# Optimization experiments

Measured on AMD Instinct MI355X. Metric: run time of the kernel, lower is better.

The kernel has to match this reference:

```python
"""Hybrid decoder layer with parallel head groups (Hymba-style integration).

One layer = pre-RMSNorm -> ONE combined input projection whose columns are
partitioned between two head groups that read the same normalised input:
  group A: differential attention (4 heads, two softmax maps per head, learned lambda,
           per-head RMSNorm, full-head rotary theta=10000), SiLU-gated;
  group B: multi-head latent attention (8 heads, low-rank compressed q and kv,
           decoupled shared rotary key), SiLU-gated;
concatenated over head groups -> ONE output projection -> residual add ->
per-layer embedding p[i] projected to D_MODEL, gated by sigmoid of the residual,
added -> final RMSNorm.

Inputs:  x (BATCH, SEQ, D_MODEL) f32, p (DEPTH, BATCH, SEQ, 256) f32,
         positions (BATCH, SEQ) int32, plus per-layer weights stacked over DEPTH.
Output:  (BATCH, SEQ, D_MODEL).
"""
import math
import jax, jax.numpy as jnp
from jax import lax
import numpy as np

D_MODEL = 1024
BATCH = 8
SEQ = 4096
DEPTH = 1

PLE_DIM = 256
ROPE_THETA = 10000.0
RMS_EPS = 1e-6
Q_BLOCK = 128

D_MIX = D_MODEL
DIFF_WIDTH = D_MIX // 2
DIFF_HEADS = 4
DIFF_HD = DIFF_WIDTH // (2 * DIFF_HEADS)
MLA_WIDTH = D_MIX - DIFF_WIDTH
MLA_HEADS = 8
MLA_NOPE = 64
MLA_ROPE = 32
MLA_V = MLA_WIDTH // MLA_HEADS
MLA_Q_LORA = 384
MLA_KV_LORA = 128
SPLIT_SIZES = (DIFF_WIDTH, DIFF_WIDTH, DIFF_WIDTH, DIFF_WIDTH,
               MLA_Q_LORA, MLA_KV_LORA, MLA_ROPE, MLA_WIDTH)
D_IN = sum(SPLIT_SIZES)


def rms_norm(x, g):
    xf = x.astype(jnp.float32)
    y = xf * lax.rsqrt(jnp.mean(xf * xf, axis=-1, keepdims=True) + RMS_EPS)
    return (y * g.astype(jnp.float32)).astype(x.dtype)


def rope(x, pos):
    d = x.shape[-1]
    inv = ROPE_THETA ** (-jnp.arange(0, d, 2, dtype=jnp.float32) / d)
    ang = pos.astype(jnp.float32)[..., None] * inv
    cos = jnp.cos(ang)[:, :, None, :]
    sin = jnp.sin(ang)[:, :, None, :]
    xf = x.astype(jnp.float32)
    x1, x2 = xf[..., : d // 2], xf[..., d // 2:]
    return jnp.concatenate([x1 * cos - x2 * sin, x2 * cos + x1 * sin], axis=-1).astype(x.dtype)


def to_blocks(t):
    b, s = t.shape[:2]
    return t.reshape(b, s // Q_BLOCK, Q_BLOCK, *t.shape[2:]).swapaxes(0, 1)


def from_blocks(t):
    nb, b, blk = t.shape[:3]
    return t.swapaxes(0, 1).reshape(b, nb * blk, *t.shape[3:])


def causal_probs(scores, start, seq):
    q_idx = start + jnp.arange(Q_BLOCK)
    k_idx = jnp.arange(seq)
    mask = k_idx[None, :] <= q_idx[:, None]
    return jax.nn.softmax(jnp.where(mask, scores, -jnp.inf), axis=-1)


def diff_attention(q, k, v, lam, pos):
    b, s, h, _, d = q.shape
    q = rope(q.reshape(b, s, 2 * h, d), pos).reshape(b, s, h, 2, d)
    k = rope(k.reshape(b, s, 2 * h, d), pos).reshape(b, s, h, 2, d)
    scale = d ** -0.5

    def block(args):
        qb, start = args
        sc = jnp.einsum('bqhmd,bkhmd->mbhqk', qb, k).astype(jnp.float32) * scale
        pr = causal_probs(sc, start, s)
        a = pr[0] - lam * pr[1]
        return jnp.einsum('bhqk,bkhe->bqhe', a.astype(v.dtype), v)

    starts = jnp.arange(s // Q_BLOCK) * Q_BLOCK
    return from_blocks(lax.map(block, (to_blocks(q), starts)))


def mla_attention(q_nope, q_rope, k_nope, k_rope, v):
    s = q_nope.shape[1]
    scale = (MLA_NOPE + MLA_ROPE) ** -0.5

    def block(args):
        qn, qr, start = args
        sc = (jnp.einsum('bqhd,bkhd->bhqk', qn, k_nope)
              + jnp.einsum('bqhr,bkr->bhqk', qr, k_rope)).astype(jnp.float32) * scale
        pr = causal_probs(sc, start, s)
        return jnp.einsum('bhqk,bkhd->bqhd', pr.astype(v.dtype), v)

    starts = jnp.arange(s // Q_BLOCK) * Q_BLOCK
    return from_blocks(lax.map(block, (to_blocks(q_nope), to_blocks(q_rope), starts)))


def setup_inputs(seed: int = 0) -> dict:
    key = jax.random.key(seed)
    ks = jax.random.split(key, 16)
    nrm = jax.random.normal
    f32 = jnp.float32
    x = nrm(ks[0], (BATCH, SEQ, D_MODEL), f32)
    p = nrm(ks[1], (DEPTH, BATCH, SEQ, PLE_DIM), f32)
    offset = jax.random.randint(ks[2], (BATCH, 1), 0, 1024, dtype=jnp.int32)
    positions = (offset + jnp.arange(SEQ, dtype=jnp.int32)[None, :]).astype(jnp.int32)
    norm_g = 1.0 + 0.02 * nrm(ks[3], (DEPTH, D_MODEL), f32)
    w_in = nrm(ks[4], (DEPTH, D_MODEL, D_IN), f32) * D_MODEL ** -0.5
    diff_lambda = 0.1 * nrm(ks[5], (DEPTH, 4, DIFF_HD), f32)
    diff_subln_g = 1.0 + 0.02 * nrm(ks[6], (DEPTH, 2 * DIFF_HD), f32)
    mla_q_norm_g = 1.0 + 0.02 * nrm(ks[7], (DEPTH, MLA_Q_LORA), f32)
    w_uq = nrm(ks[8], (DEPTH, MLA_Q_LORA, MLA_HEADS * (MLA_NOPE + MLA_ROPE)), f32) * MLA_Q_LORA ** -0.5
    mla_kv_norm_g = 1.0 + 0.02 * nrm(ks[9], (DEPTH, MLA_KV_LORA), f32)
    w_ukv = nrm(ks[10], (DEPTH, MLA_KV_LORA, MLA_HEADS * (MLA_NOPE + MLA_V)), f32) * MLA_KV_LORA ** -0.5
    w_out = nrm(ks[11], (DEPTH, D_MIX, D_MODEL), f32) * D_MIX ** -0.5
    w_ple = nrm(ks[12], (DEPTH, PLE_DIM, D_MODEL), f32) * PLE_DIM ** -0.5
    w_ple_gate = nrm(ks[13], (DEPTH, D_MODEL, D_MODEL), f32) * D_MODEL ** -0.5
    final_norm_g = 1.0 + 0.02 * nrm(ks[14], (D_MODEL,), f32)
    return {"x": x, "p": p, "positions": positions, "norm_g": norm_g, "w_in": w_in,
            "diff_lambda": diff_lambda, "diff_subln_g": diff_subln_g,
            "mla_q_norm_g": mla_q_norm_g, "w_uq": w_uq, "mla_kv_norm_g": mla_kv_norm_g,
            "w_ukv": w_ukv, "w_out": w_out, "w_ple": w_ple, "w_ple_gate": w_ple_gate,
            "final_norm_g": final_norm_g}


def reference(x, p, positions, norm_g, w_in, diff_lambda, diff_subln_g, mla_q_norm_g, w_uq,
              mla_kv_norm_g, w_ukv, w_out, w_ple, w_ple_gate, final_norm_g):
    b, s, _ = x.shape
    offsets = [int(o) for o in np.cumsum(SPLIT_SIZES)[:-1]]
    h = x
    for i in range(DEPTH):
        n = rms_norm(h, norm_g[i])
        proj = n @ w_in[i]
        dq, dk, dv, dgate, cq, ckv, kr, mgate = jnp.split(proj, offsets, axis=-1)

        lq1, lk1, lq2, lk2 = diff_lambda[i].astype(jnp.float32)
        lam_init = 0.8 - 0.6 * math.exp(-0.3 * i)
        lam = jnp.exp(jnp.sum(lq1 * lk1)) - jnp.exp(jnp.sum(lq2 * lk2)) + lam_init
        od = diff_attention(dq.reshape(b, s, DIFF_HEADS, 2, DIFF_HD),
                            dk.reshape(b, s, DIFF_HEADS, 2, DIFF_HD),
                            dv.reshape(b, s, DIFF_HEADS, 2 * DIFF_HD), lam, positions)
        od = rms_norm(od, diff_subln_g[i]) * (1.0 - lam_init)
        od = od.reshape(b, s, DIFF_WIDTH) * jax.nn.silu(dgate)

        q = (rms_norm(cq, mla_q_norm_g[i]) @ w_uq[i]).reshape(b, s, MLA_HEADS, MLA_NOPE + MLA_ROPE)
        q_nope = q[..., :MLA_NOPE]
        q_rope = rope(q[..., MLA_NOPE:], positions)
        kv = (rms_norm(ckv, mla_kv_norm_g[i]) @ w_ukv[i]).reshape(b, s, MLA_HEADS, MLA_NOPE + MLA_V)
        k_nope, v = kv[..., :MLA_NOPE], kv[..., MLA_NOPE:]
        k_rope = rope(kr[:, :, None, :], positions)[:, :, 0, :]
        om = mla_attention(q_nope, q_rope, k_nope, k_rope, v).reshape(b, s, MLA_WIDTH)
        om = om * jax.nn.silu(mgate)

        h = h + jnp.concatenate([od, om], axis=-1) @ w_out[i]

        h = h + (p[i] @ w_ple[i]) * jax.nn.sigmoid(h @ w_ple_gate[i])
    return rms_norm(h, final_norm_g)
```

## Files before the change

### kernel.hip

```cpp
#include <hip/hip_runtime.h>
#include <hip/hip_cooperative_groups.h>
#include <cstdio>
#include <cstdint>

namespace cg = cooperative_groups;
typedef unsigned short bf16_t;

constexpr int BATCH = 8, SEQ = 4096, T = BATCH * SEQ, DM = 1024, DIN = 3104, PLE_DIM = 256;
constexpr int OFF_DQ = 0, OFF_DK = 512, OFF_DV = 1024, OFF_DG = 1536, OFF_CQ = 2048, OFF_CKV = 2432, OFF_KR = 2560, OFF_MG = 2592;
constexpr int QLORA = 384, KVLORA = 128, CQP = 512;
constexpr float RMS_EPS = 1e-6f;
constexpr float LOG2E = 1.4426950408889634f;
constexpr float C2D = 0.125f * LOG2E;
constexpr float C2M = 0.10206207261596575f * LOG2E;
constexpr float LAM_INIT = 0.2f;
constexpr int NT = 512;

constexpr size_t MiB = 1u << 20;
constexpr size_t WS_CTL = 0;
constexpr size_t WS_MISC = 1 * MiB;
constexpr size_t WS_SSQQ = 1 * MiB + 65536, WS_SSQKV = WS_SSQQ + 131072, WS_SSQF = WS_SSQKV + 131072;
constexpr size_t WS_CSA = 2 * MiB, WS_CSB = 10 * MiB;
constexpr size_t WS_WIN = 14 * MiB, WS_WPLE = 21 * MiB, WS_WUQ = 22 * MiB, WS_WUKV = 23 * MiB, WS_WOUT = 24 * MiB, WS_WG = 26 * MiB;
constexpr size_t WS_PB = 28 * MiB, WS_CQ = 44 * MiB  , WS_XN = 76 * MiB, WS_OD = WS_XN;
constexpr size_t WS_QD = 140 * MiB, WS_KD = 172 * MiB, WS_PLE = WS_QD, WS_VD = 204 * MiB, WS_G = 236 * MiB, WS_HB = WS_G;
constexpr size_t WS_QM = 300 * MiB, WS_KM = 348 * MiB, WS_VM = 396 * MiB, WS_YCAT = 428 * MiB, WS_END = 492 * MiB;

struct Params {
    const float* x; const float* p; const int* pos; const float* norm_g; const float* w_in; const float* diff_lambda;
    const float* subln_g; const float* qn_g; const float* w_uq; const float* kvn_g; const float* w_ukv; const float* w_out;
    const float* w_ple; const float* w_gate; const float* final_g; float* out; unsigned char* ws;
};

__device__ __forceinline__ unsigned f2bf(float f) { unsigned u = __float_as_uint(f); return (u + 0x7fffu + ((u >> 16) & 1u)) >> 16; }
__device__ __forceinline__ float bf2f(bf16_t h) { return __uint_as_float(((unsigned)h) << 16); }
__device__ __forceinline__ float wave_sum(float v) {
#pragma unroll
    for (int o = 1; o < 64; o <<= 1) v += __shfl_xor(v, o);
    return v;
}
__device__ __forceinline__ int tid_op() { int t = threadIdx.x; asm volatile("" : "+v"(t)); return t; }
__device__ __forceinline__ int sgpr_op(int v) { asm volatile("" : "+s"(v)); return v; }
__device__ __forceinline__ float silu_f(float v) { return v / (1.f + __expf(-v)); }
__device__ __forceinline__ float sigmoid_f(float v) { return 1.f / (1.f + __expf(-v)); }

__device__ __forceinline__ void phase0(const Params& P, int bid, int nb) {
    bid = sgpr_op(bid); nb = sgpr_op(nb);
    const int tid = tid_op(), lane = tid & 63, wave = tid >> 6;
    const int gw = bid * (NT / 64) + wave, ngw = nb * (NT / 64);
    const int gt = bid * NT + tid, ngt = nb * NT;
    bf16_t* XN = (bf16_t*)(P.ws + WS_XN);
    for (int t = gw; t < T; t += ngw) {
        const float4* xr = (const float4*)(P.x + (size_t)t * DM);
        float4 v[4]; float s = 0.f;
#pragma unroll
        for (int j = 0; j < 4; ++j) { v[j] = xr[lane + 64 * j]; s += v[j].x * v[j].x + v[j].y * v[j].y + v[j].z * v[j].z + v[j].w * v[j].w; }
        s = wave_sum(s);
        const float rstd = 1.0f / sqrtf(s * (1.f / DM) + RMS_EPS);
#pragma unroll
        for (int j = 0; j < 4; ++j) {
            const float4 g = ((const float4*)P.norm_g)[lane + 64 * j];
            uint2 o; o.x = f2bf(v[j].x * rstd * g.x) | (f2bf(v[j].y * rstd * g.y) << 16); o.y = f2bf(v[j].z * rstd * g.z) | (f2bf(v[j].w * rstd * g.w) << 16);
            ((uint2*)(XN + (size_t)t * DM))[lane + 64 * j] = o;
        }
    }
    bf16_t* PB = (bf16_t*)(P.ws + WS_PB);
    for (int i = gt; i < T * PLE_DIM / 4; i += ngt) {
        const float4 v = ((const float4*)P.p)[i];
        uint2 o; o.x = f2bf(v.x) | (f2bf(v.y) << 16); o.y = f2bf(v.z) | (f2bf(v.w) << 16);
        ((uint2*)PB)[i] = o;
    }
    float2* CSA = (float2*)(P.ws + WS_CSA); float2* CSB = (float2*)(P.ws + WS_CSB);
    for (int i = gt; i < T * 32; i += ngt) {
        const int t = i >> 5, k = i & 31;
        const double inv = pow(10000.0, -(double)k / 32.0);
        const double ang = (double)P.pos[t] * inv;
        double sn, cs; sincos(ang, &sn, &cs);
        CSA[i] = make_float2((float)cs, (float)sn);
    }
    for (int i = gt; i < T * 16; i += ngt) {
        const int t = i >> 4, k = i & 15;
        const double inv = pow(10000.0, -(double)k / 16.0);
        const double ang = (double)P.pos[t] * inv;
        double sn, cs; sincos(ang, &sn, &cs);
        CSB[i] = make_float2((float)cs, (float)sn);
    }
    float* ssq = (float*)(P.ws + WS_SSQQ);
    for (int i = gt; i < 3 * T; i += ngt) ssq[i] = 0.f;
    if (bid == 0 && tid == 0) {
        float s1 = 0.f, s2 = 0.f;
        for (int i = 0; i < 64; ++i) { s1 += P.diff_lambda[i] * P.diff_lambda[64 + i]; s2 += P.diff_lambda[128 + i] * P.diff_lambda[192 + i]; }
        ((float*)(P.ws + WS_MISC))[0] = expf(s1) - expf(s2) + LAM_INIT;
    }
}

constexpr int NG_SMEM_FLOATS = 16 * 129 + 16 * 65 + 128 * 65;
__device__ __forceinline__ void ngemm_tile(const bf16_t* A, int lda, int row0, const float* W, int ldw, int col0, int ncol, int K, const float* kscale, float* smem) {
    float* As = smem; float* Bs = smem + 16 * 129; float* Cs = Bs + 16 * 65;
    const int tid = tid_op(), ty = tid >> 4, tx = tid & 15;
    float acc[4][4];
#pragma unroll
    for (int i = 0; i < 4; ++i)
#pragma unroll
        for (int j = 0; j < 4; ++j) acc[i][j] = 0.f;
#pragma unroll 1
    for (int k0 = 0; k0 < K; k0 += 16) {
        __syncthreads();
#pragma unroll
        for (int i = 0; i < 4; ++i) { const int idx = tid + i * NT, r = idx >> 4, kk = idx & 15; As[kk * 129 + r] = bf2f(A[(size_t)(row0 + r) * lda + k0 + kk]); }
#pragma unroll
        for (int i = 0; i < 2; ++i) { const int idx = tid + i * NT, kk = idx >> 6, c = idx & 63;
            float w = 0.f; if (c < ncol) { w = W[(size_t)(k0 + kk) * ldw + col0 + c]; if (kscale) w *= kscale[k0 + kk]; }
            Bs[kk * 65 + c] = w; }
        __syncthreads();
#pragma unroll
        for (int kk = 0; kk < 16; ++kk) {
            float a[4], b[4];
#pragma unroll
            for (int i = 0; i < 4; ++i) a[i] = As[kk * 129 + ty * 4 + i];
#pragma unroll
            for (int j = 0; j < 4; ++j) b[j] = Bs[kk * 65 + tx * 4 + j];
#pragma unroll
            for (int i = 0; i < 4; ++i)
#pragma unroll
                for (int j = 0; j < 4; ++j) acc[i][j] += a[i] * b[j];
        }
    }
    __syncthreads();
#pragma unroll
    for (int i = 0; i < 4; ++i)
#pragma unroll
        for (int j = 0; j < 4; ++j) Cs[(ty * 4 + i) * 65 + tx * 4 + j] = acc[i][j];
    __syncthreads();
}

__device__ __forceinline__ void phase1_naive(const Params& P, int bid, int nb, float* smem) {
    bid = sgpr_op(bid); nb = sgpr_op(nb);
    const int tid = tid_op();
// ... 850 lines not shown
    const unsigned lds0 = (unsigned)(uintptr_t)lds;
    const int q0 = qb * 256, NTL = (q0 + 256) / 64;
    const bf16_t* ksrc[NKI]; unsigned kdst[NKI]; const bf16_t* vsrc[NVI]; unsigned vdst[NVI];
#pragma unroll
    for (int i = 0; i < NKI; ++i) { const int c = (wid + 8 * i < Gm::NKCH) ? wid + 8 * i : wid; ksrc[i] = Kh + (size_t)lane * DQK + c * 8; kdst[i] = lds0 + Gm::K_OFF + c * 1024; }
#pragma unroll
    for (int i = 0; i < NVI; ++i) { const int pi = wid + 8 * i, dblk = pi >> 2, kq = pi & 3; vsrc[i] = Vh + (size_t)(16 * kq + (lane >> 2)) * VP + dblk * 32 + (lane & 3) * 8; vdst[i] = lds0 + Gm::V_OFF + pi * 1024; }
#define DMA_K(t, so) do { _Pragma("unroll") for (int i_ = 0; i_ < NKI; ++i_) glds16(ksrc[i_] + (size_t)(t) * 64 * DQK, (unsigned)__builtin_amdgcn_readfirstlane(kdst[i_] + (so) * KSLOT)); } while (0)
#define DMA_V(t, so) do { _Pragma("unroll") for (int i_ = 0; i_ < NVI; ++i_) glds16(vsrc[i_] + (size_t)(t) * 64 * VP, (unsigned)__builtin_amdgcn_readfirstlane(vdst[i_] + (so) * VSLOT)); } while (0)
    DMA_K(0, 0); DMA_V(0, 0); DMA_K(1, 1);
    float m_reg = -1e30f, l_reg = 0.f; bf16x8 qr[NKS];
#pragma unroll
    for (int d = 0; d < NCB; ++d) o[d] = f32x16{};
    { const bf16_t* Qw = Qh + (size_t)(q0 + wid * 32 + r32) * DQK + hi * 8;
#pragma unroll
      for (int d0 = 0; d0 < NKS; ++d0) qr[d0] = *(const bf16x8*)(Qw + d0 * 16); }
    LAS const unsigned char* kp0 = lds + Gm::K_OFF + hi * 1024 + r32 * 16;
    const int vb0 = (int)lds0 + Gm::V_OFF + ((lane >> 4) & 1) * 32 + (lane & 3) * 8 + (4 * hi + ((lane & 15) >> 2)) * 64;
    const int qrel = wid * 32 + r32;
#define RESC(a) do { if (__any((a) < 1.f)) { if (hi == 0) al_l[r32] = (a); asm volatile("s_waitcnt lgkmcnt(0)" ::: "memory"); \
    _Pragma("unroll") for (int d_ = 0; d_ < NCB; ++d_) _Pragma("unroll") for (int r_ = 0; r_ < 16; ++r_) o[d_][r_] *= al_l[crow(r_, hi)]; } } while (0)
#define CMASK(P0, P1, t) do { const int jb_ = (t) - (NTL - 4); if (jb_ >= 0) cmask(P0, P1, jb_, qrel, hi); } while (0)
    int sp = 2, sc = 0, sn = 1;
#define ROT() do { const int t_ = sp; sp = sc; sc = sn; sn = t_; } while (0)
    f32x16 pA0, pA1, pB0, pB1; float alA, alB; bf16x8 pa0, pa1, pa2, pa3;
    asm volatile("s_waitcnt vmcnt(0)" ::: "memory"); __builtin_amdgcn_s_barrier();
    DMA_K(2, sp); DMA_V(1, sn);
    qkt<NKS>(pA0, pA1, kp0 + sc * KSLOT, qr); CMASK(pA0, pA1, 0); partialSM(pA0, pA1, m_reg, alA);
    WAIT_BAR(3); ROT();
#define STEP(C0, C1, alC, P0, P1, alP, t) do { \
    if ((t) + 2 < NTL) DMA_K((t) + 2, sp); if ((t) + 1 < NTL) DMA_V((t) + 1, sn); \
    SBAR(); qkt<NKS>(C0, C1, kp0 + sc * KSLOT, qr); \
    finishSM(P0, P1, alP, l_reg, pa0, pa1, pa2, pa3); SBAR(); \
    pv_all<NCB>(o, vb0 + sp * VSLOT, pa0, pa1, pa2, pa3); CMASK(C0, C1, t); partialSM(C0, C1, m_reg, alC); \
    RESC(alC); \
    if ((t) + 2 < NTL) { WAIT_BAR(3); } else if ((t) + 1 < NTL) { if (NVI == 2) { WAIT_BAR(2); } else { WAIT_BAR(1); } } else { WAIT_BAR(0); } \
    ROT(); } while (0)
#pragma unroll 1
    for (int t = 1; t + 1 < NTL; t += 2) { STEP(pB0, pB1, alB, pA0, pA1, alA, t); STEP(pA0, pA1, alA, pB0, pB1, alB, t + 1); }
    STEP(pB0, pB1, alB, pA0, pA1, alA, NTL - 1);
    finishSM(pB0, pB1, alB, l_reg, pa0, pa1, pa2, pa3); SBAR();
    pv_all<NCB>(o, vb0 + sp * VSLOT, pa0, pa1, pa2, pa3);
    if (hi == 0) li_l[r32] = l_reg; asm volatile("s_waitcnt lgkmcnt(0)" ::: "memory");
#pragma unroll
    for (int r = 0; r < 16; ++r) rli[r] = __builtin_amdgcn_rcpf(li_l[crow(r, hi)]);
    WAIT_BAR(0);
#undef DMA_K
#undef DMA_V
#undef RESC
#undef CMASK
#undef ROT
#undef STEP
}
template <int DV, bool GATED>
__device__ __forceinline__ void store_rows(LAS const bf16_t* stg, bf16_t* out, const bf16_t* gate, int pitch, int lane) {
    constexpr int CPR = DV / 8;
#pragma unroll
    for (int i = 0; i < (32 * CPR) / 64; ++i) { const int id = i * 64 + lane, row = id / CPR, ch = id % CPR; const u32x4 v = *(LAS const u32x4*)(stg + row * DV + ch * 8);
        if constexpr (!GATED) { *(u32x4*)(out + (size_t)row * pitch + ch * 8) = v; }
        else { const u32x4 g = *(const u32x4*)(gate + (size_t)row * pitch + ch * 8); u32x4 w;
            w.x = cvtpk(__uint_as_float(v.x << 16) * __uint_as_float(g.x << 16), __uint_as_float(v.x & 0xffff0000u) * __uint_as_float(g.x & 0xffff0000u));
            w.y = cvtpk(__uint_as_float(v.y << 16) * __uint_as_float(g.y << 16), __uint_as_float(v.y & 0xffff0000u) * __uint_as_float(g.y & 0xffff0000u));
            w.z = cvtpk(__uint_as_float(v.z << 16) * __uint_as_float(g.z << 16), __uint_as_float(v.z & 0xffff0000u) * __uint_as_float(g.z & 0xffff0000u));
            w.w = cvtpk(__uint_as_float(v.w << 16) * __uint_as_float(g.w << 16), __uint_as_float(v.w & 0xffff0000u) * __uint_as_float(g.w & 0xffff0000u));
            *(u32x4*)(out + (size_t)row * pitch + ch * 8) = w; } }
}
__device__ __forceinline__ void mla_unit(const bf16_t* Qh, const bf16_t* Kh, const bf16_t* Vh, int qb, bf16_t* YC, const bf16_t* G, LAS unsigned char* lds) {
    typedef Geo<96, 64> Gm; f32x16 o[2]; float rli[16];
    attn_pass<96, 64, 64>(Qh, Kh, Vh, qb, lds, o, rli);
    const int tid = tid_op(), lane = tid & 63, r32 = lane & 31, hi = lane >> 5; const int wid = __builtin_amdgcn_readfirstlane(tid >> 6);
    LAS bf16_t* stg = (LAS bf16_t*)(lds + Gm::STG_OFF + wid * 4096);
#pragma unroll
    for (int r = 0; r < 16; ++r) { const int orow = crow(r, hi);
#pragma unroll
        for (int d0 = 0; d0 < 2; ++d0) stg[orow * 64 + d0 * 32 + r32] = (bf16_t)f2bf(o[d0][r] * rli[r]); }
    asm volatile("s_waitcnt lgkmcnt(0)" ::: "memory");
    const size_t ro = (size_t)(qb * 256 + wid * 32) * 1024;
    store_rows<64, true>(stg, YC + ro, G + ro, 1024, lane);
    asm volatile("s_waitcnt lgkmcnt(0)" ::: "memory");
    __syncthreads();
}
__device__ __forceinline__ void diff_unit(const bf16_t* Q0, const bf16_t* K0, const bf16_t* Vh, int qb, bf16_t* YC, const bf16_t* G, const float* subln_g, float lam, LAS unsigned char* lds) {
    typedef Geo<64, 128> Gm; f32x16 o[4]; float rli[16];
    const int tid = tid_op(), lane = tid & 63, r32 = lane & 31, hi = lane >> 5; const int wid = __builtin_amdgcn_readfirstlane(tid >> 6);
    LAS unsigned* park = (LAS unsigned*)(lds + Gm::STG_OFF + wid * 8192);
    attn_pass<64, 128, 128>(Q0, K0, Vh, qb, lds, o, rli);
#pragma unroll
    for (int r = 0; r < 16; r += 2)
#pragma unroll
        for (int d0 = 0; d0 < 4; ++d0) park[((r >> 1) * 4 + d0) * 64 + lane] = cvtpk(o[d0][r] * rli[r], o[d0][r + 1] * rli[r + 1]);
    attn_pass<64, 128, 128>(Q0 + (size_t)SEQ * 64, K0 + (size_t)SEQ * 64, Vh, qb, lds, o, rli);
    asm volatile("s_waitcnt lgkmcnt(0)" ::: "memory");
    float ss[16];
#pragma unroll
    for (int r = 0; r < 16; r += 2) { float s0 = 0.f, s1 = 0.f;
#pragma unroll
        for (int d0 = 0; d0 < 4; ++d0) { const unsigned w = park[((r >> 1) * 4 + d0) * 64 + lane];
            const float a = __uint_as_float(w << 16) - lam * (o[d0][r] * rli[r]), b = __uint_as_float(w & 0xffff0000u) - lam * (o[d0][r + 1] * rli[r + 1]);
            o[d0][r] = a; o[d0][r + 1] = b; s0 += a * a; s1 += b * b; }
        ss[r] = s0; ss[r + 1] = s1; }
#pragma unroll
    for (int r = 0; r < 16; ++r) { float v = ss[r];
        v += __shfl_xor(v, 1); v += __shfl_xor(v, 2); v += __shfl_xor(v, 4); v += __shfl_xor(v, 8); v += __shfl_xor(v, 16);
        ss[r] = __builtin_amdgcn_rsqf(v * (1.f / 128.f) + RMS_EPS) * (1.f - LAM_INIT); }
    float gcol[4];
#pragma unroll
    for (int d0 = 0; d0 < 4; ++d0) gcol[d0] = subln_g[d0 * 32 + r32];
    asm volatile("s_waitcnt lgkmcnt(0)" ::: "memory");
    LAS bf16_t* stg = (LAS bf16_t*)park;
#pragma unroll
    for (int r = 0; r < 16; ++r) { const int orow = crow(r, hi);
#pragma unroll
        for (int d0 = 0; d0 < 4; ++d0) stg[orow * 128 + d0 * 32 + r32] = (bf16_t)f2bf(o[d0][r] * ss[r] * gcol[d0]); }
    asm volatile("s_waitcnt lgkmcnt(0)" ::: "memory");
    const size_t ro = (size_t)(qb * 256 + wid * 32) * 1024;
    store_rows<128, true>(stg, YC + ro, G + ro, 1024, lane);
    asm volatile("s_waitcnt lgkmcnt(0)" ::: "memory");
    __syncthreads();
}
#undef SBAR
#undef WAIT_BAR
}

__device__ __forceinline__ void phase2_v2(const Params& P, LAS unsigned char* lds) {
    const bf16_t* QD = (const bf16_t*)(P.ws + WS_QD); const bf16_t* KD = (const bf16_t*)(P.ws + WS_KD); const bf16_t* VD = (const bf16_t*)(P.ws + WS_VD);
    const bf16_t* QM = (const bf16_t*)(P.ws + WS_QM); const bf16_t* KM = (const bf16_t*)(P.ws + WS_KM); const bf16_t* VM = (const bf16_t*)(P.ws + WS_VM);
    const bf16_t* G = (const bf16_t*)(P.ws + WS_G); bf16_t* YC = (bf16_t*)(P.ws + WS_YCAT);
    const float lam = ((const float*)(P.ws + WS_MISC))[0];
    const int Gn = (int)gridDim.x, bx = (int)blockIdx.x, vcu = (Gn % 8 == 0) ? (bx % 8) * (Gn / 8) + bx / 8 : bx;
#pragma unroll 1
    for (int it = vcu; it < 256 + 512; it += Gn) {
        if (it < 256) {
            const int bh4 = it >> 3, sidx = it & 7, b = bh4 >> 2, h = bh4 & 3;
#pragma unroll 1
            for (int half = 0; half < 2; ++half) { const int qb = half == 0 ? 15 - sidx : sidx;
                att2::diff_unit(QD + (size_t)(b * 8 + 2 * h) * SEQ * 64, KD + (size_t)(b * 8 + 2 * h) * SEQ * 64, VD + (size_t)(b * 4 + h) * SEQ * 128, qb,
                                YC + (size_t)b * SEQ * 1024 + h * 128, G + (size_t)b * SEQ * 1024 + h * 128, P.subln_g, lam, lds); }
        } else {
            const int rem = it - 256, bh = rem >> 3, sidx = rem & 7, b = bh >> 3, hh = bh & 7;
#pragma unroll 1
            for (int half = 0; half < 2; ++half) { const int qb = half == 0 ? 15 - sidx : sidx;
                att2::mla_unit(QM + (size_t)bh * SEQ * 96, KM + (size_t)bh * SEQ * 96, VM + (size_t)bh * SEQ * 64, qb, YC + (size_t)b * SEQ * 1024 + 512 + hh * 64, G + (size_t)b * SEQ * 1024 + 512 + hh * 64, lds); }
        }
    }
// ... 58 lines not shown
    }
    nloc = mine > 0u ? mine : 1u; nx = cnt > 0u ? cnt : 1u;
}

__device__ __forceinline__ void xcd_barrier(const XcdBarrier& b) {
    asm volatile("s_waitcnt vmcnt(0)" ::: "memory");
    __syncthreads();
    if (threadIdx.x == 0) {
        unsigned* bar = b.bar;
        __builtin_amdgcn_s_waitcnt(0);
        unsigned nloc = b.st[0], nx = b.st[1];
        if (nloc == 0u) { xcd_barrier_complete(bar, b.x, nloc, nx); b.st[0] = nloc; b.st[1] = nx; }
        const unsigned old = xb_add(&bar[XB_XSUB(b.x)], 1u);
        const unsigned gen = old / nloc;
        if (old + 1u == (gen + 1u) * nloc) {
            __builtin_amdgcn_fence(__ATOMIC_RELEASE, "agent");
            asm volatile("s_waitcnt vmcnt(0)" ::: "memory");
            const unsigned og = xb_add(&bar[XB_TOP], 1u);
            const unsigned tg = og / nx;
            if (og + 1u == (tg + 1u) * nx) xb_add(&bar[XB_TOPGEN], 1u);
            else XB_SPIN(xb_ld(&bar[XB_TOPGEN]) == tg, bar);
            __builtin_amdgcn_fence(__ATOMIC_ACQUIRE, "agent");
            xb_add(&bar[XB_XGEN(b.x)], 1u);
            asm volatile("s_waitcnt vmcnt(0)" ::: "memory");
        } else {
            XB_SPIN(xb_ld(&bar[XB_XGEN(b.x)]) == gen, bar);
            __builtin_amdgcn_fence(__ATOMIC_ACQUIRE, "agent");
            asm volatile("s_waitcnt vmcnt(0)" ::: "memory");
        }
    }
    __syncthreads();
}

#ifndef OPT_P1
#define OPT_P1 1
#endif
#ifndef OPT_P2
#define OPT_P2 2
#endif
#ifndef OPT_P15
#define OPT_P15 1
#endif
#ifndef OPT_P3
#define OPT_P3 1
#endif
#ifndef OPT_P4
#define OPT_P4 1
#endif
constexpr int LDS_BYTES = 163840;
__global__ void __launch_bounds__(NT, 2) fwd_megakernel(Params P) {
    extern __shared__ __attribute__((aligned(16))) unsigned char lds_raw[];
    LAS unsigned char* lds = (LAS unsigned char*)lds_raw;
    float* smem = (float*)lds_raw;
    cg::grid_group grid = cg::this_grid();
    const int bid = blockIdx.x, nb = gridDim.x;
    for (int u = threadIdx.x; u < (LDS_BYTES - LDSCTL_OFF) / 4; u += NT) ((LAS unsigned*)(lds + LDSCTL_OFF))[u] = 0u;
    __syncthreads();
    const XcdBarrier bar = xcd_barrier_post((unsigned*)(P.ws + WS_CTL) + CW_BAR, (volatile LAS unsigned*)(lds + MISC_OFF) + 8);
    phase0(P, bid, nb);
    phase0_weights(P, bid, nb, lds);
    grid.sync();
#if OPT_P1
    phase1_gemm(P, lds);
#else
    phase1_naive(P, bid, nb, smem);
#endif
    xcd_barrier(bar);
#if OPT_P15
    phase15_gemm(P, lds);
#else
    phase15_naive(P, bid, nb, smem);
#endif
    xcd_barrier(bar);
#if OPT_P2 == 2
    phase2_v2(P, lds);
    xcd_barrier(bar);
#elif OPT_P2
    phase2_mfma(P, lds);
    xcd_barrier(bar);
    phase25_naive(P, bid, nb);
    xcd_barrier(bar);
#else
    phase2_naive(P, bid, nb, smem);
    xcd_barrier(bar);
    phase25_naive(P, bid, nb);
    xcd_barrier(bar);
#endif
#if OPT_P3
    phase3_gemm(P, lds);
#else
    phase3_naive(P, bid, nb, smem);
#endif
    xcd_barrier(bar);
#if OPT_P4
    phase4_gemm(P, lds);
#else
    phase4_naive(P, bid, nb, smem);
#endif
    xcd_barrier(bar);
    phase5(P, bid, nb);
}

extern "C" void kernel_launch(void* const* d_in, const int* in_sizes, int n_in, void* d_out, int out_size, void* d_ws, size_t ws_size, hipStream_t stream) {
    if (n_in != 15 || out_size != T * DM || ws_size < WS_END) { fprintf(stderr, "kernel_launch: unexpected shapes (n_in %d out %d ws %zu)\n", n_in, out_size, ws_size); return; }
    static int grid_blocks = 0;
    if (!grid_blocks) {
        int dev = 0, cus = 0, per_cu = 0;
        (void)hipGetDevice(&dev);
        (void)hipDeviceGetAttribute(&cus, hipDeviceAttributeMultiprocessorCount, dev);
        if (hipFuncSetAttribute((const void*)fwd_megakernel, hipFuncAttributeMaxDynamicSharedMemorySize, LDS_BYTES) != hipSuccess) { fprintf(stderr, "kernel_launch: hipFuncSetAttribute failed\n"); return; }
        if (hipOccupancyMaxActiveBlocksPerMultiprocessor(&per_cu, (const void*)fwd_megakernel, NT, LDS_BYTES) != hipSuccess || per_cu < 1) { fprintf(stderr, "kernel_launch: occupancy query says %d blocks/CU\n", per_cu); return; }
        grid_blocks = cus;
    }
    Params P{};
    P.x = (const float*)d_in[0]; P.p = (const float*)d_in[1]; P.pos = (const int*)d_in[2]; P.norm_g = (const float*)d_in[3]; P.w_in = (const float*)d_in[4];
    P.diff_lambda = (const float*)d_in[5]; P.subln_g = (const float*)d_in[6]; P.qn_g = (const float*)d_in[7]; P.w_uq = (const float*)d_in[8]; P.kvn_g = (const float*)d_in[9];
    P.w_ukv = (const float*)d_in[10]; P.w_out = (const float*)d_in[11]; P.w_ple = (const float*)d_in[12]; P.w_gate = (const float*)d_in[13]; P.final_g = (const float*)d_in[14];
    P.out = (float*)d_out; P.ws = (unsigned char*)d_ws;
    if (hipMemsetAsync((char*)d_ws + WS_CTL, 0, 65536, stream) != hipSuccess) { fprintf(stderr, "kernel_launch: memset failed\n"); return; }
    void* args[] = {&P};
    hipError_t e = hipLaunchCooperativeKernel((void*)fwd_megakernel, dim3(grid_blocks), dim3(NT), args, LDS_BYTES, stream);
    if (e != hipSuccess) fprintf(stderr, "cooperative launch failed: %s (grid %d)\n", hipGetErrorString(e), grid_blocks);
}
```

Baseline: 1.291 ms.

## Add software-pipelined attention pass, cheaper rope tables, custom barrier, normal launch

Adds attn_pass3, a new attention inner step that interleaves the QK^T MFMAs with V transpose-loads, the row-sum and bf16 packing of the previous tile's probabilities, and spreads the exp2 work across the PV MFMAs. Both the MLA and differential attention units now use it by default. Phase 0 processes two rows per wave in the RMSNorm loop and computes rope tables with hoisted per-lane frequencies and hardware sin/cos on range-reduced revolutions instead of double-precision sincos. The grid.sync is replaced with the existing XCD barrier and the cooperative launch with a plain launch. This risks precision loss in the rope tables and depends on all blocks being co-resident without the cooperative-launch guarantee.

New measurement: 1.220 ms. 5.5% less time.

```diff
diff --git a/kernel.hip b/kernel.hip
--- a/kernel.hip
+++ b/kernel.hip
@@ -50,18 +50,24 @@
     const int gw = bid * (NT / 64) + wave, ngw = nb * (NT / 64);
     const int gt = bid * NT + tid, ngt = nb * NT;
     bf16_t* XN = (bf16_t*)(P.ws + WS_XN);
-    for (int t = gw; t < T; t += ngw) {
-        const float4* xr = (const float4*)(P.x + (size_t)t * DM);
-        float4 v[4]; float s = 0.f;
-#pragma unroll
-        for (int j = 0; j < 4; ++j) { v[j] = xr[lane + 64 * j]; s += v[j].x * v[j].x + v[j].y * v[j].y + v[j].z * v[j].z + v[j].w * v[j].w; }
-        s = wave_sum(s);
-        const float rstd = 1.0f / sqrtf(s * (1.f / DM) + RMS_EPS);
+    for (int t = gw; t < T; t += 2 * ngw) {
+        const int t2 = t + ngw;
+        const bool has2 = t2 < T;
+        const float4* xr = (const float4*)(P.x + (size_t)t * DM); const float4* xr2 = (const float4*)(P.x + (size_t)(has2 ? t2 : t) * DM);
+        float4 v[4], w[4]; float s = 0.f, s2 = 0.f;
+#pragma unroll
+        for (int j = 0; j < 4; ++j) { v[j] = xr[lane + 64 * j]; w[j] = xr2[lane + 64 * j]; }
+#pragma unroll
+        for (int j = 0; j < 4; ++j) { s += v[j].x * v[j].x + v[j].y * v[j].y + v[j].z * v[j].z + v[j].w * v[j].w; s2 += w[j].x * w[j].x + w[j].y * w[j].y + w[j].z * w[j].z + w[j].w * w[j].w; }
+        s = wave_sum(s); s2 = wave_sum(s2);
+        const float rstd = 1.0f / sqrtf(s * (1.f / DM) + RMS_EPS), rstd2 = 1.0f / sqrtf(s2 * (1.f / DM) + RMS_EPS);
 #pragma unroll
         for (int j = 0; j < 4; ++j) {
             const float4 g = ((const float4*)P.norm_g)[lane + 64 * j];
             uint2 o; o.x = f2bf(v[j].x * rstd * g.x) | (f2bf(v[j].y * rstd * g.y) << 16); o.y = f2bf(v[j].z * rstd * g.z) | (f2bf(v[j].w * rstd * g.w) << 16);
             ((uint2*)(XN + (size_t)t * DM))[lane + 64 * j] = o;
+            if (has2) { uint2 o2; o2.x = f2bf(w[j].x * rstd2 * g.x) | (f2bf(w[j].y * rstd2 * g.y) << 16); o2.y = f2bf(w[j].z * rstd2 * g.z) | (f2bf(w[j].w * rstd2 * g.w) << 16);
+                ((uint2*)(XN + (size_t)t2 * DM))[lane + 64 * j] = o2; }
         }
     }
     bf16_t* PB = (bf16_t*)(P.ws + WS_PB);
@@ -71,19 +77,15 @@
         ((uint2*)PB)[i] = o;
     }
     float2* CSA = (float2*)(P.ws + WS_CSA); float2* CSB = (float2*)(P.ws + WS_CSB);
-    for (int i = gt; i < T * 32; i += ngt) {
-        const int t = i >> 5, k = i & 31;
-        const double inv = pow(10000.0, -(double)k / 32.0);
-        const double ang = (double)P.pos[t] * inv;
-        double sn, cs; sincos(ang, &sn, &cs);
-        CSA[i] = make_float2((float)cs, (float)sn);
-    }
-    for (int i = gt; i < T * 16; i += ngt) {
-        const int t = i >> 4, k = i & 15;
-        const double inv = pow(10000.0, -(double)k / 16.0);
-        const double ang = (double)P.pos[t] * inv;
-        double sn, cs; sincos(ang, &sn, &cs);
-        CSB[i] = make_float2((float)cs, (float)sn);
+    {
+        const double invA = pow(10000.0, -(double)(gt & 31) / 32.0) * 0.15915494309189535, invB = pow(10000.0, -(double)(gt & 15) / 16.0) * 0.15915494309189535;
+        if ((ngt & 31) == 0) {
+            for (int i = gt; i < T * 32; i += ngt) { double rev = (double)P.pos[i >> 5] * invA; rev -= floor(rev); const float rf = (float)rev; CSA[i] = make_float2(__builtin_amdgcn_cosf(rf), __builtin_amdgcn_sinf(rf)); }
+            for (int i = gt; i < T * 16; i += ngt) { double rev = (double)P.pos[i >> 4] * invB; rev -= floor(rev); const float rf = (float)rev; CSB[i] = make_float2(__builtin_amdgcn_cosf(rf), __builtin_amdgcn_sinf(rf)); }
+        } else {
+            for (int i = gt; i < T * 32; i += ngt) { double rev = (double)P.pos[i >> 5] * pow(10000.0, -(double)(i & 31) / 32.0) * 0.15915494309189535; rev -= floor(rev); const float rf = (float)rev; CSA[i] = make_float2(__builtin_amdgcn_cosf(rf), __builtin_amdgcn_sinf(rf)); }
+            for (int i = gt; i < T * 16; i += ngt) { double rev = (double)P.pos[i >> 4] * pow(10000.0, -(double)(i & 15) / 16.0) * 0.15915494309189535; rev -= floor(rev); const float rf = (float)rev; CSB[i] = make_float2(__builtin_amdgcn_cosf(rf), __builtin_amdgcn_sinf(rf)); }
+        }
     }
     float* ssq = (float*)(P.ws + WS_SSQQ);
     for (int i = gt; i < 3 * T; i += ngt) ssq[i] = 0.f;
@@ -1040,6 +1042,127 @@
 #undef ROT
 #undef STEP
 }
+typedef short v4i16_t __attribute__((ext_vector_type(4)));
+__device__ __forceinline__ s16x4 vtr(LAS const unsigned char* p) { return __builtin_bit_cast(s16x4, __builtin_amdgcn_ds_read_tr16_b64_v4i16((LAS v4i16_t*)p)); }
+#define PIN(x) asm volatile("" : "+v"(x))
+#define PEL(P0, P1, e) ((e) < 16 ? P0[(e) & 15] : P1[(e) & 15])
+template <int NKS, int NCB>
+__device__ __forceinline__ void step3(f32x16& C0, f32x16& C1, f32x16& P0, f32x16& P1, float alP, float& alC, float& m_reg, float& l_reg, f32x16 (&o)[NCB], const bf16x8 (&qr)[NKS],
+                                      LAS const unsigned char* kp, LAS const unsigned char* vp, bool band, int jb, int qrel, int hi) {
+    constexpr int NQK = 2 * NKS, NPV = 4 * NCB, A_PER = (32 + NQK - 1) / NQK, C_PER = (16 + NQK - 1) / NQK, E_PER = 32 / NPV;
+    bf16x8 kfr[NQK]; s16x4 vlo[NPV], vhi[NPV]; u32x4 pw[4]; float sacc = 0.f;
+    kfr[0] = *(LAS const bf16x8*)(kp); kfr[1] = *(LAS const bf16x8*)(kp + 512);
+#pragma unroll
+    for (int f = 0; f < NQK; ++f) {
+        if (f + 2 < NQK) kfr[f + 2] = *(LAS const bf16x8*)(kp + ((f + 2) >> 1) * 2048 + ((f + 2) & 1) * 512);
+        if (f < 8) { const int ks = f / NCB, d0 = f % NCB; vlo[f] = vtr(vp + d0 * 4096 + ks * 1024); vhi[f] = vtr(vp + d0 * 4096 + ks * 1024 + 512); }
+        SBAR();
+        if (f & 1) C1 = __builtin_amdgcn_mfma_f32_32x32x16_bf16(kfr[f], qr[f >> 1], f < 2 ? f32x16{} : C1, 0, 0, 0);
+        else       C0 = __builtin_amdgcn_mfma_f32_32x32x16_bf16(kfr[f], qr[f >> 1], f < 2 ? f32x16{} : C0, 0, 0, 0);
+#pragma unroll
+        for (int k = 0; k < A_PER; ++k) { const int e = f * A_PER + k; if (e < 32) sacc += PEL(P0, P1, e); }
+        PIN(sacc);
+#pragma unroll
+        for (int k = 0; k < C_PER; ++k) { const int i2 = f * C_PER + k; if (i2 < 16) { pw[i2 >> 2][i2 & 3] = cvtpk(PEL(P0, P1, 2 * i2), PEL(P0, P1, 2 * i2 + 1)); PIN(pw[i2 >> 2]); } }
+        SBAR();
+    }
+    l_reg = l_reg * alP + sacc;
+    if (band) { asm volatile("; band tile" ::: "memory"); cmask(C0, C1, jb, qrel, hi); }
+    float pmax = fmaxf(fmaxf(C0[0], C0[1]), C1[0]);
+#pragma unroll
+    for (int r = 1; r < 16; ++r) { pmax = fmaxf(pmax, C1[r]); if (r > 1) pmax = fmaxf(pmax, C0[r]); }
+    { auto rr = __builtin_amdgcn_permlane32_swap(__float_as_uint(pmax), __float_as_uint(pmax), false, false); pmax = fmaxf(__uint_as_float(rr[0]), __uint_as_float(rr[1])); }
+    float mn;
+    if (__builtin_expect(__all(pmax - m_reg <= THR), 1)) { mn = m_reg; alC = 1.f; }
+    else { mn = fmaxf(m_reg, pmax); alC = __builtin_amdgcn_exp2f(m_reg - mn); m_reg = mn; }
+    SBAR();
+#pragma unroll
+    for (int g = 0; g < NPV; ++g) {
+        if (NPV == 16 && g < 8) { const int g2 = g + 8, ks = g2 / NCB, d0 = g2 % NCB; vlo[g2] = vtr(vp + d0 * 4096 + ks * 1024); vhi[g2] = vtr(vp + d0 * 4096 + ks * 1024 + 512); }
+        SBAR();
+        { const int ks = g / NCB, d0 = g % NCB;
+          const bf16x8 vf = (bf16x8){vlo[g][0], vlo[g][1], vlo[g][2], vlo[g][3], vhi[g][0], vhi[g][1], vhi[g][2], vhi[g][3]};
+          o[d0] = __builtin_amdgcn_mfma_f32_32x32x16_bf16(__builtin_bit_cast(bf16x8, pw[ks]), vf, o[d0], 0, 0, 0); }
+#pragma unroll
+        for (int k = 0; k < E_PER; ++k) { const int e = g * E_PER + k;
+            if (e < 16) C0[e & 15] = __builtin_amdgcn_exp2f(C0[e & 15] - mn); else C1[e & 15] = __builtin_amdgcn_exp2f(C1[e & 15] - mn); }
+        if (g * E_PER < 16) PIN(C0); else PIN(C1);
+        SBAR();
+    }
+}
+template <int DQK, int DV, int VP>
+__device__ __forceinline__ void attn_pass3(const bf16_t* Qh, const bf16_t* Kh, const bf16_t* Vh, int qb, LAS unsigned char* lds, f32x16 (&o)[DV / 32], float (&rli)[16]) {
+    typedef Geo<DQK, DV> Gm; constexpr int NCB = Gm::NCB, NKS = Gm::NKS, NKI = Gm::NKI, NVI = Gm::NVI, KSLOT = Gm::KSLOT, VSLOT = Gm::VSLOT;
+    static_assert(Gm::NDMA == 3, "the ring waits below count 3 LDS-DMA pieces per wave and step (NVI of them V pieces)");
+    const int tid = tid_op(), lane = tid & 63, r32 = lane & 31, hi = lane >> 5; const int wid = __builtin_amdgcn_readfirstlane(tid >> 6);
+    LAS float* wsf = (LAS float*)(lds + Gm::WS_OFF) + wid * 64; LAS float* li_l = wsf; LAS float* al_l = wsf + 32;
+    const unsigned lds0 = (unsigned)(uintptr_t)lds;
+    const int q0 = qb * 256, NTL = (q0 + 256) / 64;
+    const bf16_t* ksrc[NKI]; unsigned kdst[NKI]; const bf16_t* vsrc[NVI]; unsigned vdst[NVI];
+#pragma unroll
+    for (int i = 0; i < NKI; ++i) { const int c = (wid + 8 * i < Gm::NKCH) ? wid + 8 * i : wid; ksrc[i] = Kh + (size_t)lane * DQK + c * 8; kdst[i] = lds0 + Gm::K_OFF + c * 1024; }
+#pragma unroll
+    for (int i = 0; i < NVI; ++i) { const int pi = wid + 8 * i, dblk = pi >> 2, kq = pi & 3; vsrc[i] = Vh + (size_t)(16 * kq + (lane >> 2)) * VP + dblk * 32 + (lane & 3) * 8; vdst[i] = lds0 + Gm::V_OFF + pi * 1024; }
+#define DMA_K(t, so) do { _Pragma("unroll") for (int i_ = 0; i_ < NKI; ++i_) glds16(ksrc[i_] + (size_t)(t) * 64 * DQK, (unsigned)__builtin_amdgcn_readfirstlane(kdst[i_] + (so) * KSLOT)); } while (0)
+#define DMA_V(t, so) do { _Pragma("unroll") for (int i_ = 0; i_ < NVI; ++i_) glds16(vsrc[i_] + (size_t)(t) * 64 * VP, (unsigned)__builtin_amdgcn_readfirstlane(vdst[i_] + (so) * VSLOT)); } while (0)
+    DMA_K(0, 0); DMA_V(0, 0); DMA_K(1, 1);
+    float m_reg = -1e30f, l_reg = 0.f; bf16x8 qr[NKS];
+#pragma unroll
+    for (int d = 0; d < NCB; ++d) o[d] = f32x16{};
+    { const bf16_t* Qw = Qh + (size_t)(q0 + wid * 32 + r32) * DQK + hi * 8;
+#pragma unroll
+      for (int d0 = 0; d0 < NKS; ++d0) qr[d0] = *(const bf16x8*)(Qw + d0 * 16); }
+    LAS const unsigned char* kp0 = lds + Gm::K_OFF + hi * 1024 + r32 * 16;
+    LAS const unsigned char* vp0 = lds + Gm::V_OFF + ((lane >> 4) & 1) * 32 + (lane & 3) * 8 + (4 * hi + ((lane & 15) >> 2)) * 64;
+    const int qrel = wid * 32 + r32;
+#define RESC(a) do { if (__any((a) < 1.f)) { if (hi == 0) al_l[r32] = (a); asm volatile("s_waitcnt lgkmcnt(0)" ::: "memory"); \
+    _Pragma("unroll") for (int d_ = 0; d_ < NCB; ++d_) _Pragma("unroll") for (int r_ = 0; r_ < 16; ++r_) o[d_][r_] *= al_l[crow(r_, hi)]; } } while (0)
+    int sp = 2, sc = 0, sn = 1;
+#define ROT() do { const int t_ = sp; sp = sc; sc = sn; sn = t_; } while (0)
+    f32x16 pA0, pA1, pB0, pB1; float alA, alB;
+    asm volatile("s_waitcnt vmcnt(0)" ::: "memory"); __builtin_amdgcn_s_barrier();
+    DMA_K(2, sp); DMA_V(1, sn);
+    att2::qkt<NKS>(pA0, pA1, kp0 + sc * KSLOT, qr); if (NTL == 4) cmask(pA0, pA1, 0, qrel, hi);
+    { float pmax = pA0[0];
+#pragma unroll
+      for (int r = 1; r < 16; ++r) pmax = fmaxf(pmax, pA0[r]);
+#pragma unroll
+      for (int r = 0; r < 16; ++r) pmax = fmaxf(pmax, pA1[r]);
+      { auto rr = __builtin_amdgcn_permlane32_swap(__float_as_uint(pmax), __float_as_uint(pmax), false, false); pmax = fmaxf(__uint_as_float(rr[0]), __uint_as_float(rr[1])); }
+      m_reg = pmax; alA = 0.f;
+#pragma unroll
+      for (int r = 0; r < 16; ++r) { pA0[r] = __builtin_amdgcn_exp2f(pA0[r] - pmax); pA1[r] = __builtin_amdgcn_exp2f(pA1[r] - pmax); } }
+    WAIT_BAR(3); ROT();
+#define STEP(C0, C1, alC, P0, P1, alP, t) do { \
+    if ((t) + 2 < NTL) DMA_K((t) + 2, sp); if ((t) + 1 < NTL) DMA_V((t) + 1, sn); \
+    SBAR(); step3<NKS, NCB>(C0, C1, P0, P1, alP, alC, m_reg, l_reg, o, qr, kp0 + sc * KSLOT, vp0 + sp * VSLOT, (t) >= NTL - 4, (t) - (NTL - 4), qrel, hi); \
+    RESC(alC); \
+    if ((t) + 2 < NTL) { WAIT_BAR(3); } else if ((t) + 1 < NTL) { if (NVI == 2) { WAIT_BAR(2); } else { WAIT_BAR(1); } } else { WAIT_BAR(0); } \
+    ROT(); } while (0)
+#pragma unroll 1
+    for (int t = 1; t + 1 < NTL; t += 2) { STEP(pB0, pB1, alB, pA0, pA1, alA, t); STEP(pA0, pA1, alA, pB0, pB1, alB, t + 1); }
+    STEP(pB0, pB1, alB, pA0, pA1, alA, NTL - 1);
+    { float ps = 0.f;
+#pragma unroll
+      for (int r = 0; r < 16; ++r) ps += pB0[r] + pB1[r];
+      l_reg = l_reg * alB + ps;
+#define PK8(P, B) __builtin_bit_cast(bf16x8, (u32x4){cvtpk(P[B], P[B + 1]), cvtpk(P[B + 2], P[B + 3]), cvtpk(P[B + 4], P[B + 5]), cvtpk(P[B + 6], P[B + 7])})
+      const bf16x8 pa0 = PK8(pB0, 0), pa1 = PK8(pB0, 8), pa2 = PK8(pB1, 0), pa3 = PK8(pB1, 8);
+#undef PK8
+      SBAR(); att2::pv_all<NCB>(o, (int)lds0 + Gm::V_OFF + ((lane >> 4) & 1) * 32 + (lane & 3) * 8 + (4 * hi + ((lane & 15) >> 2)) * 64 + sp * VSLOT, pa0, pa1, pa2, pa3); }
+    { auto rr = __builtin_amdgcn_permlane32_swap(__float_as_uint(l_reg), __float_as_uint(l_reg), false, false); l_reg = __uint_as_float(rr[0]) + __uint_as_float(rr[1]); }
+    if (hi == 0) li_l[r32] = l_reg; asm volatile("s_waitcnt lgkmcnt(0)" ::: "memory");
+#pragma unroll
+    for (int r = 0; r < 16; ++r) rli[r] = __builtin_amdgcn_rcpf(li_l[crow(r, hi)]);
+    WAIT_BAR(0);
+#undef DMA_K
+#undef DMA_V
+#undef RESC
+#undef ROT
+#undef STEP
+}
+#undef PIN
+#undef PEL
 template <int DV, bool GATED>
 __device__ __forceinline__ void store_rows(LAS const bf16_t* stg, bf16_t* out, const bf16_t* gate, int pitch, int lane) {
     constexpr int CPR = DV / 8;
@@ -1053,9 +1176,12 @@
             w.w = cvtpk(__uint_as_float(v.w << 16) * __uint_as_float(g.w << 16), __uint_as_float(v.w & 0xffff0000u) * __uint_as_float(g.w & 0xffff0000u));
             *(u32x4*)(out + (size_t)row * pitch + ch * 8) = w; } }
 }
+#ifndef ATTN_PASS
+#define ATTN_PASS attn_pass3
+#endif
 __device__ __forceinline__ void mla_unit(const bf16_t* Qh, const bf16_t* Kh, const bf16_t* Vh, int qb, bf16_t* YC, const bf16_t* G, LAS unsigned char* lds) {
     typedef Geo<96, 64> Gm; f32x16 o[2]; float rli[16];
-    attn_pass<96, 64, 64>(Qh, Kh, Vh, qb, lds, o, rli);
+    ATTN_PASS<96, 64, 64>(Qh, Kh, Vh, qb, lds, o, rli);
     const int tid = tid_op(), lane = tid & 63, r32 = lane & 31, hi = lane >> 5; const int wid = __builtin_amdgcn_readfirstlane(tid >> 6);
     LAS bf16_t* stg = (LAS bf16_t*)(lds + Gm::STG_OFF + wid * 4096);
 #pragma unroll
@@ -1072,12 +1198,12 @@
     typedef Geo<64, 128> Gm; f32x16 o[4]; float rli[16];
     const int tid = tid_op(), lane = tid & 63, r32 = lane & 31, hi = lane >> 5; const int wid = __builtin_amdgcn_readfirstlane(tid >> 6);
     LAS unsigned* park = (LAS unsigned*)(lds + Gm::STG_OFF + wid * 8192);
-    attn_pass<64, 128, 128>(Q0, K0, Vh, qb, lds, o, rli);
+    ATTN_PASS<64, 128, 128>(Q0, K0, Vh, qb, lds, o, rli);
 #pragma unroll
     for (int r = 0; r < 16; r += 2)
 #pragma unroll
         for (int d0 = 0; d0 < 4; ++d0) park[((r >> 1) * 4 + d0) * 64 + lane] = cvtpk(o[d0][r] * rli[r], o[d0][r + 1] * rli[r + 1]);
-    attn_pass<64, 128, 128>(Q0 + (size_t)SEQ * 64, K0 + (size_t)SEQ * 64, Vh, qb, lds, o, rli);
+    ATTN_PASS<64, 128, 128>(Q0 + (size_t)SEQ * 64, K0 + (size_t)SEQ * 64, Vh, qb, lds, o, rli);
     asm volatile("s_waitcnt lgkmcnt(0)" ::: "memory");
     float ss[16];
 #pragma unroll
@@ -1242,14 +1368,13 @@
     extern __shared__ __attribute__((aligned(16))) unsigned char lds_raw[];
     LAS unsigned char* lds = (LAS unsigned char*)lds_raw;
     float* smem = (float*)lds_raw;
-    cg::grid_group grid = cg::this_grid();
     const int bid = blockIdx.x, nb = gridDim.x;
     for (int u = threadIdx.x; u < (LDS_BYTES - LDSCTL_OFF) / 4; u += NT) ((LAS unsigned*)(lds + LDSCTL_OFF))[u] = 0u;
     __syncthreads();
     const XcdBarrier bar = xcd_barrier_post((unsigned*)(P.ws + WS_CTL) + CW_BAR, (volatile LAS unsigned*)(lds + MISC_OFF) + 8);
     phase0(P, bid, nb);
     phase0_weights(P, bid, nb, lds);
-    grid.sync();
+    xcd_barrier(bar);
 #if OPT_P1
     phase1_gemm(P, lds);
 #else
@@ -1308,7 +1433,7 @@
     P.w_ukv = (const float*)d_in[10]; P.w_out = (const float*)d_in[11]; P.w_ple = (const float*)d_in[12]; P.w_gate = (const float*)d_in[13]; P.final_g = (const float*)d_in[14];
     P.out = (float*)d_out; P.ws = (unsigned char*)d_ws;
     if (hipMemsetAsync((char*)d_ws + WS_CTL, 0, 65536, stream) != hipSuccess) { fprintf(stderr, "kernel_launch: memset failed\n"); return; }
-    void* args[] = {&P};
-    hipError_t e = hipLaunchCooperativeKernel((void*)fwd_megakernel, dim3(grid_blocks), dim3(NT), args, LDS_BYTES, stream);
-    if (e != hipSuccess) fprintf(stderr, "cooperative launch failed: %s (grid %d)\n", hipGetErrorString(e), grid_blocks);
-}
+    hipLaunchKernelGGL(fwd_megakernel, dim3(grid_blocks), dim3(NT), LDS_BYTES, stream, P);
+    const hipError_t e = hipPeekAtLastError();
+    if (e != hipSuccess) fprintf(stderr, "launch failed: %s (grid %d)\n", hipGetErrorString(e), grid_blocks);
+}
```
